# Performance work log

Hardware: AMD Instinct MI355X
Metric: run time of the kernel (lower is better)

## Reference

```python
"""Two-layer hybrid decoder trunk with parallel head groups (Hymba-style).

Each layer is one mixer sub-layer. The normalised residual stream is adaLN-modulated by a
per-sequence conditioning vector c. A single combined input projection feeds two parallel
head groups:
  * group A: RWKV-7 time mixing (8 heads x 64) with data-dependent vector decay and a
    generalised delta-rule state update;
  * group B: forgetting attention, FoX (8 heads x 64): causal softmax attention with a
    cumulative log-forget-gate bias, evaluated over 128-query blocks.
The projection also produces a SiLU gate path of the full mixing width (Mamba-style). Branch
outputs are concatenated over head groups, multiplied by the SiLU gate, and passed through a
single output projection. The residual update is DeepNorm post-LN:
  x <- LN(alpha * x + (1 + gate_c) * sublayer(x)).

Inputs:
  x : (BATCH, SEQ, D_MODEL) float32
  c : (BATCH, D_MODEL) float32
  per-layer parameters stacked on a leading DEPTH axis.
Output:
  (BATCH, SEQ, D_MODEL)
"""
import jax, jax.numpy as jnp
from jax import lax

D_MODEL = 1024
BATCH = 2
SEQ = 16384
DEPTH = 2

HEAD_DIM = 64
RWKV_WIDTH = D_MODEL // 2
FOX_WIDTH = D_MODEL - RWKV_WIDTH
MIX_WIDTH = RWKV_WIDTH + FOX_WIDTH
RWKV_HEADS = RWKV_WIDTH // HEAD_DIM
FOX_HEADS = FOX_WIDTH // HEAD_DIM
DECAY_LORA = 64
ICLR_LORA = 64
Q_BLOCK = 128
LN_EPS = 1e-5
GN_EPS = 64e-5
DEEPNORM_ALPHA = (2 * DEPTH) ** 0.25
DEEPNORM_BETA = (8 * DEPTH) ** -0.25

RW_R0 = 0
RW_K0 = RW_R0 + RWKV_WIDTH
RW_V0 = RW_K0 + RWKV_WIDTH
RW_WD0 = RW_V0 + RWKV_WIDTH
RW_AD0 = RW_WD0 + DECAY_LORA
RW_END = RW_AD0 + ICLR_LORA
FX_Q0 = RW_END
FX_K0 = FX_Q0 + FOX_WIDTH
FX_V0 = FX_K0 + FOX_WIDTH
FX_F0 = FX_V0 + FOX_WIDTH
FX_END = FX_F0 + FOX_HEADS
GATE0 = FX_END
P_TOTAL = GATE0 + MIX_WIDTH


def _layer_norm(x, g, b, eps=LN_EPS):
    x32 = x.astype(jnp.float32)
    mu = jnp.mean(x32, axis=-1, keepdims=True)
    var = jnp.mean(jnp.square(x32 - mu), axis=-1, keepdims=True)
    return ((x32 - mu) * lax.rsqrt(var + eps)).astype(x.dtype) * g + b


def _rwkv7_scan(r, decay, k, v, kk, kka):
    """RWKV-7 recurrence. All inputs (B, T, H, N) float32.
    S_t = S_{t-1} diag(w_t) - (S_{t-1} kk_t)(kk_t*a_t)^T + v_t k_t^T ;  y_t = S_t r_t
    S: (B, H, N_v, N_k)."""
    B, T, H, N = r.shape

    def step(S, inp):
        r_t, w_t, k_t, v_t, kk_t, b_t = inp
        sa = jnp.einsum('bhvk,bhk->bhv', S, kk_t)
        S = (S * w_t[:, :, None, :]
             - sa[..., None] * b_t[:, :, None, :]
             + v_t[..., None] * k_t[:, :, None, :])
        y = jnp.einsum('bhvk,bhk->bhv', S, r_t)
        return S, y

    S0 = jnp.zeros((B, H, N, N), jnp.float32)
    xs = (jnp.moveaxis(r, 1, 0), jnp.moveaxis(decay, 1, 0), jnp.moveaxis(k, 1, 0),
          jnp.moveaxis(v, 1, 0), jnp.moveaxis(kk, 1, 0), jnp.moveaxis(kka, 1, 0))
    _, ys = lax.scan(step, S0, xs)
    return jnp.moveaxis(ys, 0, 1)


def _fox_attention(q, k, v, log_f):
    """Forgetting attention. q,k,v: (B, T, H, D); log_f: (B, T, H) float32.
    logit[t,s] = q_t.k_s/sqrt(D) + sum_{s<j<=t} log f_j, causal; swept in Q_BLOCK query blocks."""
    B, T, H, D = q.shape
    qh = q.transpose(0, 2, 1, 3)
    kh = k.transpose(0, 2, 1, 3)
    vh = v.transpose(0, 2, 1, 3)
    cum = jnp.cumsum(log_f, axis=1).transpose(0, 2, 1)
    key_pos = jnp.arange(T)
    scale = D ** -0.5

    def block(i):
        start = i * Q_BLOCK
        qb = lax.dynamic_slice_in_dim(qh, start, Q_BLOCK, axis=2)
        cb = lax.dynamic_slice_in_dim(cum, start, Q_BLOCK, axis=2)
        s = (jnp.einsum('bhqd,bhkd->bhqk', qb, kh).astype(jnp.float32) * scale
             + cb[..., None] - cum[:, :, None, :])
        q_pos = start + jnp.arange(Q_BLOCK)
        s = jnp.where(q_pos[:, None] >= key_pos[None, :], s, -jnp.inf)
        p = jax.nn.softmax(s, axis=-1)
        return jnp.einsum('bhqk,bhkd->bhqd', p.astype(vh.dtype), vh)

    out = lax.map(block, jnp.arange(T // Q_BLOCK))
    return out.transpose(1, 0, 3, 2, 4).reshape(B, T, H * D)


def _hybrid_layer(x, c, w_ada, b_ada, w_in, rwkv_mix, w0, w_up, a0, a_up, k_k, k_a, r_k,
                  gn_g, gn_b, fox_bf, w_out, ln_g, ln_b):
    B, T, _ = x.shape
    mod = c @ w_ada + b_ada
    shift, scale, gate = jnp.split(mod, 3, axis=-1)
    h = x * (1.0 + scale[:, None, :]) + shift[:, None, :]

    proj = h @ w_in

    rw = proj[..., :RW_END]
    rw_prev = jnp.pad(rw, ((0, 0), (1, 0), (0, 0)))[:, :-1]
    rw = rw + (rw_prev - rw) * rwkv_mix
    hs = (B, T, RWKV_HEADS, HEAD_DIM)
    r = rw[..., RW_R0:RW_K0].astype(jnp.float32)
    k = rw[..., RW_K0:RW_V0].astype(jnp.float32)
    v = rw[..., RW_V0:RW_WD0].astype(jnp.float32)
    w_low = rw[..., RW_WD0:RW_AD0].astype(jnp.float32)
    a_low = rw[..., RW_AD0:RW_END].astype(jnp.float32)
    w_log = -jax.nn.softplus(-(w0 + jnp.tanh(w_low) @ w_up)) - 0.5
    decay = jnp.exp(-jnp.exp(w_log))
    a = jax.nn.sigmoid(a0 + a_low @ a_up)
    kk = (k * k_k).reshape(hs)
    kk = kk / jnp.maximum(jnp.sqrt(jnp.sum(kk * kk, axis=-1, keepdims=True)), 1e-12)
    k = k * (1.0 + (a - 1.0) * k_a)
    r_h, k_h, v_h, a_h = r.reshape(hs), k.reshape(hs), v.reshape(hs), a.reshape(hs)
    y_a = _rwkv7_scan(r_h, decay.reshape(hs), k_h, v_h, kk, kk * a_h)
    mu = jnp.mean(y_a, axis=-1, keepdims=True)
    var = jnp.mean(jnp.square(y_a - mu), axis=-1, keepdims=True)
    y_a = ((y_a - mu) * lax.rsqrt(var + GN_EPS)).reshape(B, T, RWKV_WIDTH) * gn_g + gn_b
    bonus = jnp.sum(r_h * k_h * r_k.reshape(RWKV_HEADS, HEAD_DIM), axis=-1, keepdims=True) * v_h
    y_a = (y_a + bonus.reshape(B, T, RWKV_WIDTH)).astype(x.dtype)

    fs = (B, T, FOX_HEADS, HEAD_DIM)
    q_f = proj[..., FX_Q0:FX_K0].reshape(fs)
    k_f = proj[..., FX_K0:FX_V0].reshape(fs)
    v_f = proj[..., FX_V0:FX_F0].reshape(fs)
    log_f = jax.nn.log_sigmoid(proj[..., FX_F0:FX_END].astype(jnp.float32) + fox_bf)
    y_b = _fox_attention(q_f, k_f, v_f, log_f).astype(x.dtype)

    g_path = jax.nn.silu(proj[..., GATE0:P_TOTAL])
    y = jnp.concatenate([y_a, y_b], axis=-1) * g_path
    out = y @ w_out

    return _layer_norm(DEEPNORM_ALPHA * x + (1.0 + gate[:, None, :]) * out, ln_g, ln_b)


def setup_inputs(seed: int = 0) -> dict:
    key = jax.random.key(seed)
    ks = jax.random.split(key, 24)
    f32 = jnp.float32
    nrm = lambda k, shape, s: (jax.random.normal(k, shape, f32) * s)

    x = jax.random.normal(ks[0], (BATCH, SEQ, D_MODEL), f32)
    c = jax.random.normal(ks[1], (BATCH, D_MODEL), f32)
    emb_ln_g = 1.0 + nrm(ks[2], (D_MODEL,), 0.02)
    emb_ln_b = nrm(ks[3], (D_MODEL,), 0.02)

    w_ada = nrm(ks[4], (DEPTH, D_MODEL, 3 * D_MODEL), 0.1 * D_MODEL ** -0.5)
    b_ada = nrm(ks[5], (DEPTH, 3 * D_MODEL), 0.01)
    col_scale = (jnp.ones((P_TOTAL,), f32)
                 .at[RW_V0:RW_WD0].set(DEEPNORM_BETA)
                 .at[FX_V0:FX_F0].set(DEEPNORM_BETA))
    w_in = nrm(ks[6], (DEPTH, D_MODEL, P_TOTAL), D_MODEL ** -0.5) * col_scale
    rwkv_mix = jax.random.uniform(ks[7], (DEPTH, RW_END), f32)
    w0 = jax.random.uniform(ks[8], (DEPTH, RWKV_WIDTH), f32, -6.0, -1.0)
    w_up = nrm(ks[9], (DEPTH, DECAY_LORA, RWKV_WIDTH), 0.1 * DECAY_LORA ** -0.5)
    a0 = nrm(ks[10], (DEPTH, RWKV_WIDTH), 0.1)
    a_up = nrm(ks[11], (DEPTH, ICLR_LORA, RWKV_WIDTH), 0.1 * ICLR_LORA ** -0.5)
    k_k = 0.85 + nrm(ks[12], (DEPTH, RWKV_WIDTH), 0.02)
    k_a = 1.0 + nrm(ks[13], (DEPTH, RWKV_WIDTH), 0.02)
    r_k = nrm(ks[14], (DEPTH, RWKV_WIDTH), 0.1)
    gn_g = 1.0 + nrm(ks[15], (DEPTH, RWKV_WIDTH), 0.02)
    gn_b = nrm(ks[16], (DEPTH, RWKV_WIDTH), 0.02)
    fox_bf = 3.0 + nrm(ks[17], (DEPTH, FOX_HEADS), 0.5)
    w_out = nrm(ks[18], (DEPTH, MIX_WIDTH, D_MODEL), MIX_WIDTH ** -0.5) * DEEPNORM_BETA
    ln_g = 1.0 + nrm(ks[19], (DEPTH, D_MODEL), 0.02)
    ln_b = nrm(ks[20], (DEPTH, D_MODEL), 0.02)
    return {"x": x, "c": c, "emb_ln_g": emb_ln_g, "emb_ln_b": emb_ln_b,
            "w_ada": w_ada, "b_ada": b_ada, "w_in": w_in, "rwkv_mix": rwkv_mix,
            "w0": w0, "w_up": w_up, "a0": a0, "a_up": a_up, "k_k": k_k, "k_a": k_a,
            "r_k": r_k, "gn_g": gn_g, "gn_b": gn_b, "fox_bf": fox_bf, "w_out": w_out,
            "ln_g": ln_g, "ln_b": ln_b}


def reference(x, c, emb_ln_g, emb_ln_b, w_ada, b_ada, w_in, rwkv_mix, w0, w_up, a0, a_up,
              k_k, k_a, r_k, gn_g, gn_b, fox_bf, w_out, ln_g, ln_b):
    h = _layer_norm(x, emb_ln_g, emb_ln_b)
    for l in range(DEPTH):
        h = _hybrid_layer(h, c, w_ada[l], b_ada[l], w_in[l], rwkv_mix[l], w0[l], w_up[l],
                          a0[l], a_up[l], k_k[l], k_a[l], r_k[l], gn_g[l], gn_b[l],
                          fox_bf[l], w_out[l], ln_g[l], ln_b[l])
    return h
```

## Files before the change

kernel.hip:

```cpp
#include <hip/hip_runtime.h>
#include <cstdio>
#include <cstdint>
namespace pg8 {
#define PG8_LAS __attribute__((address_space(3)))
typedef unsigned short bf16_t;
typedef short bf16x8 __attribute__((ext_vector_type(8)));
typedef float f32x4 __attribute__((ext_vector_type(4)));
typedef unsigned u32x4 __attribute__((ext_vector_type(4)));
constexpr int BM = 256, BK = 64, HALF = 128, HTB = HALF * BK * 2  , STAGE_BYTES = 8 * HTB, NXCD = 8, WGM = 8;

__host__ __device__ __forceinline__ int lds_byte(int r, int c) { const int st = (r >> 4) * 2 + (c >> 5), rr = r & 15, cc = c & 31, ob = rr * 64 + cc * 2; return st * 1024 + (ob ^ (((ob >> 9) & 1) << 5)); }
__host__ __device__ __forceinline__ void stage_rc(int b, int& R, int& C) { const int st = b / 1024, sb = b % 1024, swz = sb ^ (((sb >> 9) & 1) << 5); R = (st >> 1) * 16 + swz / 64; C = (st & 1) * 32 + (swz % 64) / 2; }
__host__ __device__ __forceinline__ int perm32(int rho) { const int n = rho >> 4, i = rho & 15; return 8 * (i >> 2) + 4 * n + (i & 3); }

struct Unit { int pm, pn; };
struct Gemm { const bf16_t* A; const bf16_t* Bt; int M, N, K; };

struct StaticOrder {
    int nM, nN, nwg, G, c;
    __host__ __device__ void init(int M, int N, int G_, int c_) { nM = M / BM; nN = N / BM; nwg = nM * nN; G = G_; c = c_; }
    __host__ __device__ bool next(int i, Unit& u) const {
        const long L = (long)i * G + c; if (L >= nwg) return false;
        int wgid = (int)L; { const int q = nwg / NXCD, r = nwg % NXCD, xcd = wgid % NXCD, off = wgid / NXCD; wgid = (xcd < r ? xcd * (q + 1) : r * (q + 1) + (xcd - r) * q) + off; }
        const int nig = WGM * nN, gid = wgid / nig, fm = gid * WGM, gsz = (nM - fm) < WGM ? (nM - fm) : WGM;
// ... 135 lines not shown
        if (!has_next) break;
#pragma unroll
        for (int a = 0; a < 2; ++a)
#pragma unroll
            for (int b = 0; b < 2; ++b)
#pragma unroll
                for (int m = 0; m < 4; ++m)
#pragma unroll
                    for (int n = 0; n < 2; ++n) acc[a][b][m][n] = (f32x4){0.f, 0.f, 0.f, 0.f};
        cur = nxt; cA = nA; cB = nB; ++ui;
        if constexpr (ALIGN_EPI) { if (wr == 1) PG8_BAR; }
    }
    PG8_WAIT_V(0);
    if constexpr (!ALIGN_EPI) { if (wr == 0) PG8_BAR; }
    PG8_BAR;
    if constexpr (Epi::AFTER_DRAIN) { E.fused(acc, cur, wr, wc, fr, fq, lds, wid, lane); S.done(cur); }
#undef PG8_SA
#undef PG8_SB
#undef PG8_STAGE
#undef PG8_LDA
#undef PG8_LDB
#undef PG8_MMA
#undef PG8_WAIT_V
#undef PG8_WAIT_L
#undef PG8_BAR
#undef PG8_SCHED
}
}
#include <hip/hip_cooperative_groups.h>
namespace cg = cooperative_groups;
#define LAS __attribute__((address_space(3)))
typedef unsigned short bf16;
typedef float f32x4 __attribute__((ext_vector_type(4)));
typedef float f32x2 __attribute__((ext_vector_type(2)));
typedef float f32x16 __attribute__((ext_vector_type(16)));
typedef short bf16x8 __attribute__((ext_vector_type(8)));
typedef short s16x4 __attribute__((ext_vector_type(4)));
typedef unsigned u32x4 __attribute__((ext_vector_type(4)));
typedef unsigned u32x2 __attribute__((ext_vector_type(2)));
typedef __bf16 bf16x2_t __attribute__((ext_vector_type(2)));

constexpr int BATCH = 2, T = 16384, D = 1024, M = BATCH * T, DEPTH = 2;
constexpr int NPROJ = 4352, NSRC = 4232;
constexpr int LDA = 1280, LDV = 512, LDB = 2560;
constexpr float LN_EPS = 1e-5f, GN_EPS = 64e-5f;
constexpr float DN_ALPHA = 1.41421356237f;
constexpr float C2 = 0.125f * 1.4426950408889634f;
constexpr float L2E = 1.4426950408889634f;
constexpr size_t MiB = 1u << 20;
constexpr size_t WS_CTL = 0, CTL_ZERO_BYTES = 1 * MiB;
constexpr size_t WS_WIN = 2 * MiB, WS_WOUT = 20 * MiB, WS_CUM = 24 * MiB, WS_SCS = 25 * MiB, WS_SCN = 30 * MiB;
constexpr size_t WS_XN = WS_SCN, WS_YM = WS_SCN;
constexpr size_t WS_LORA = 29 * MiB;
constexpr size_t WS_PA = 190 * MiB, WS_YA = WS_PA, WS_PV = 270 * MiB, WS_PB = 302 * MiB, WS_VS = 462 * MiB, WS_FS = 494 * MiB, WS_END = 502 * MiB;
constexpr int CW_QUEUE = 64;
constexpr int CW_KMAX = 1024;
constexpr int CW_MOD = 16384;
constexpr int LDS_BYTES = 147456;
#ifndef PROBE_REP
#define PROBE_REP 0
#endif

__device__ __forceinline__ unsigned f2bf(float f) { unsigned u = __builtin_bit_cast(unsigned, f); return (u + 0x7fffu + ((u >> 16) & 1u)) >> 16; }
__device__ __forceinline__ unsigned pk2(float lo, float hi) { return f2bf(lo) | (f2bf(hi) << 16); }
__device__ __forceinline__ float bf2f(unsigned short v) { return __uint_as_float(((unsigned)v) << 16); }
__device__ __forceinline__ float bflo(unsigned w) { return __uint_as_float(w << 16); }
__device__ __forceinline__ float bfhi(unsigned w) { return __uint_as_float(w & 0xffff0000u); }
__device__ __forceinline__ unsigned cvtpk(float lo, float hi) { f32x2 v = {lo, hi}; bf16x2_t b = __builtin_convertvector(v, bf16x2_t); return __builtin_bit_cast(unsigned, b); }
__device__ __forceinline__ float row16_sum(float x) {
    x += __uint_as_float(__builtin_amdgcn_update_dpp(0, __float_as_uint(x), 0xB1, 0xF, 0xF, true));
    x += __uint_as_float(__builtin_amdgcn_update_dpp(0, __float_as_uint(x), 0x4E, 0xF, 0xF, true));
    x += __uint_as_float(__builtin_amdgcn_update_dpp(0, __float_as_uint(x), 0x141, 0xF, 0xF, true));
    x += __uint_as_float(__builtin_amdgcn_update_dpp(0, __float_as_uint(x), 0x140, 0xF, 0xF, true));
    return x;
}
__device__ __forceinline__ float wave_sum(float v) { v = row16_sum(v); v += __shfl_xor(v, 16); v += __shfl_xor(v, 32); return v; }
__device__ __forceinline__ float fast_sigmoid(float x) { return 1.f / (1.f + __expf(-x)); }

struct Args { const float* in[21]; float* out; unsigned char* ws; };

struct EpiProj {
    static constexpr bool PERM = true, AFTER_DRAIN = false;
    bf16 *PA, *PVb, *PB;
    __device__ __forceinline__ void operator()(const pg8::f32x4 (&acc)[2][2][4][2], const pg8::Unit& u, int wr, int wc, int fr, int fq) const {
        const int row0 = u.pm * 256 + wr * 64 + fr; const int pn = u.pn;
        bf16* base; int ldc, colt; float sc = 1.f; bool act = false;
        if (pn < 4) { base = PA; ldc = LDA; colt = pn * 256; }
        else if (pn < 6) { base = PVb; ldc = LDV; colt = (pn - 4) * 256; }
        else if (pn == 6) { base = PA; ldc = LDA; colt = 1024; }
        else { base = PB; ldc = LDB; colt = (pn - 7) * 256; if (pn < 9) sc = C2; if (pn >= 13) act = true; }
        const int col0 = colt + wc * 32 + 8 * fq;
#pragma unroll
        for (int ai = 0; ai < 2; ++ai)
#pragma unroll
            for (int m = 0; m < 4; ++m) { bf16* rowp = base + (size_t)(row0 + ai * 128 + m * 16) * ldc + col0;
#pragma unroll
                for (int bj = 0; bj < 2; ++bj) { pg8::f32x4 v0 = acc[ai][bj][m][0], v1 = acc[ai][bj][m][1];
                    if (act) {
#pragma unroll
                        for (int e = 0; e < 4; ++e) { v0[e] = v0[e] * fast_sigmoid(v0[e]); v1[e] = v1[e] * fast_sigmoid(v1[e]); } }
                    v0 = v0 * sc; v1 = v1 * sc; u32x4 w; w.x = cvtpk(v0[0], v0[1]); w.y = cvtpk(v0[2], v0[3]); w.z = cvtpk(v1[0], v1[1]); w.w = cvtpk(v1[2], v1[3]);
                    *(u32x4*)(rowp + bj * 128) = w; } }
    }
};
struct EpiOut {
    static constexpr bool PERM = false, AFTER_DRAIN = false;
    float* hz; const float* modl;
// ... 189 lines not shown
            __syncthreads();
#pragma unroll 1
            for (int g = 0; g < 4; ++g) {
                const int tl0 = g * 8, mg = m0 + 32 * tr + tl0, tg = t0 + 32 * tr + tl0;
                float cr[8], ck[8], cv[8];
#pragma unroll
                for (int tt = 0; tt < 8; ++tt) { cr[tt] = bf2f(PA[(size_t)(mg + tt) * LDA + c]); ck[tt] = bf2f(PA[(size_t)(mg + tt) * LDA + 512 + c]); cv[tt] = bf2f(PV[(size_t)(mg + tt) * LDV + c]); }
                float rr[8], kkr[8], kp[8], vv[8], av[8], omw[8], red[32];
#pragma unroll
                for (int tt = 0; tt < 8; ++tt) {
                    const float prr = tt ? cr[tt - 1] : pr, prk = tt ? ck[tt - 1] : pk, prv = tt ? cv[tt - 1] : pv;
                    const float r = cr[tt] + (prr - cr[tt]) * mix_r, k = ck[tt] + (prk - ck[tt]) * mix_k; vv[tt] = cv[tt] + (prv - cv[tt]) * mix_v;
                    const float wl = w0c + bf2f(CL[(tl0 + tt) * 1024 + c]), al = a0c + bf2f(CL[(tl0 + tt) * 1024 + 512 + c]);
                    const float z = -wl; const float sp = fmaxf(z, 0.f) + __logf(1.f + __expf(-fabsf(z)));
                    const float e = __expf(-sp - 0.5f); omw[tt] = 1.f - __expf(-e);
                    av[tt] = fast_sigmoid(al);
                    kkr[tt] = k * kkc; kp[tt] = k * (1.f + (av[tt] - 1.f) * kac); rr[tt] = r;
                    red[tt] = kkr[tt] * kkr[tt]; red[8 + tt] = kkr[tt] * av[tt] * r; red[16 + tt] = kp[tt] * r; red[24 + tt] = r * kp[tt] * rkc;
                }
                pr = cr[7]; pk = ck[7]; pv = cv[7];
#pragma unroll
                for (int i = 0; i < 32; ++i) red[i] = row16_sum(red[i]);
#pragma unroll
                for (int o = 16; o < 64; o <<= 1) {
#pragma unroll
                    for (int i = 0; i < 32; ++i) red[i] += __shfl_xor(red[i], o); }
#pragma unroll
                for (int tt = 0; tt < 8; ++tt) {
                    const float inv = 1.f / fmaxf(sqrtf(red[tt]), 1e-12f);
                    const float kk = kkr[tt] * inv, bbv = kk * av[tt], wr = (1.f - omw[tt]) * rr[tt];
                    bf16* rec = SCN + ((size_t)bh * T + tg + tt) * 320 + lane;
                    rec[0] = (bf16)f2bf(kk); rec[64] = (bf16)f2bf(wr); rec[128] = (bf16)f2bf(omw[tt]); rec[192] = (bf16)f2bf(bbv); rec[256] = (bf16)f2bf(kp[tt]);
                    VS[(size_t)(mg + tt) * 512 + c] = (bf16)f2bf(vv[tt]);
                    if (lane == 0) { f32x4 sc = {red[8 + tt] * inv, red[16 + tt], red[24 + tt], 0.f}; *(f32x4*)(SCS + ((size_t)bh * T + tg + tt) * 4) = sc; }
                }
            }
            __syncthreads();
        }
    }
    __syncthreads();
}

__device__ __forceinline__ float dppf(float x, const int ctrl_sel) {
    unsigned u = __float_as_uint(x), r;
    if (ctrl_sel == 0) r = __builtin_amdgcn_update_dpp(0, u, 0xB1, 0xF, 0xF, true);
    else if (ctrl_sel == 1) r = __builtin_amdgcn_update_dpp(0, u, 0x4E, 0xF, 0xF, true);
    else r = __builtin_amdgcn_update_dpp(0, u, 0x141, 0xF, 0xF, true);
    return __uint_as_float(r);
}
__device__ __forceinline__ float red8(float x) { x += dppf(x, 0); x += dppf(x, 1); x += dppf(x, 2); return x; }
constexpr int SC_CH = 32, SC_STEP = 1024, SC_BUF = SC_CH * SC_STEP, SC_VOFF = 2 * SC_BUF, SC_SOFF = SC_VOFF + 2 * SC_CH * 64 * 4, SC_ROWB = SC_SOFF + 2 * SC_CH * 16;
constexpr int NSEG = 16, SEGLEN = T / NSEG;
typedef float f32x4m __attribute__((ext_vector_type(4)));
template <bool PASSC> __device__ __forceinline__ void scan_task(const Args& a, LAS unsigned char* lds, int bh, int seg, int tid, int lane, int wave) {
    const int b = bh >> 3, h = bh & 7;
    const int t0 = seg * SEGLEN;
    const bf16* SCN = (const bf16*)(a.ws + WS_SCN) + ((size_t)bh * T + t0) * 320;
    const float* SCS = (const float*)(a.ws + WS_SCS) + ((size_t)bh * T + t0) * 4;
    const bf16* VS = (const bf16*)(a.ws + WS_VS) + ((size_t)b * T + t0) * 512 + h * 64;
    float* YA = (float*)(a.ws + WS_YA) + ((size_t)b * T + t0) * 512 + h * 64;
    float* FSb = (float*)(a.ws + WS_FS) + (size_t)bh * NSEG * 128 * 64;
    constexpr int NCH = SEGLEN / SC_CH;
    const int n16 = lane & 15, g = lane >> 4;
    const bool ident = !PASSC && wave >= 4;
    const bool active = PASSC ? (wave < 4) : true;
    const int row = 16 * (wave & 3) + n16;
    f32x4 Sf[4];
#pragma unroll
    for (int i = 0; i < 4; ++i) Sf[i] = (f32x4){0.f, 0.f, 0.f, 0.f};
    __syncthreads();
    if constexpr (PASSC) {
        LAS float* rowb = (LAS float*)(lds + SC_ROWB);
        const int crow_ = tid >> 3, kq = (tid & 7) * 8;
        f32x4 c0 = {0.f, 0.f, 0.f, 0.f}, c1 = c0;
        LAS float* pbuf = (LAS float*)lds;
        f32x4 pr0, pr1;
        if (seg > 0) { const float* Pk = FSb + ((size_t)0 * 128 + 64 + crow_) * 64 + kq; pr0 = *(const f32x4*)Pk; pr1 = *(const f32x4*)(Pk + 4); }
        for (int k = 0; k < seg; ++k) {
            const float* Uk = FSb + ((size_t)k * 128 + crow_) * 64 + kq;
            f32x4 a0 = *(const f32x4*)Uk, a1 = *(const f32x4*)(Uk + 4);
            *(LAS f32x4*)(rowb + crow_ * 64 + kq) = c0; *(LAS f32x4*)(rowb + crow_ * 64 + kq + 4) = c1;
            *(LAS f32x4*)(pbuf + crow_ * 64 + kq) = pr0; *(LAS f32x4*)(pbuf + crow_ * 64 + kq + 4) = pr1;
            __syncthreads();
            if (k + 1 < seg) { const float* Pn = FSb + ((size_t)(k + 1) * 128 + 64 + crow_) * 64 + kq; pr0 = *(const f32x4*)Pn; pr1 = *(const f32x4*)(Pn + 4); }
#pragma unroll 4
            for (int jj = 0; jj < 64; ++jj) { const float sj = rowb[crow_ * 64 + jj]; a0 += *(const LAS f32x4*)(pbuf + jj * 64 + kq) * sj; a1 += *(const LAS f32x4*)(pbuf + jj * 64 + kq + 4) * sj; }
            c0 = a0; c1 = a1;
            __syncthreads();
        }
        *(LAS f32x4*)(rowb + crow_ * 64 + kq) = c0; *(LAS f32x4*)(rowb + crow_ * 64 + kq + 4) = c1;
        __syncthreads();
        if (active) {
#pragma unroll
            for (int t4 = 0; t4 < 4; ++t4) Sf[t4] = *(const LAS f32x4*)(rowb + row * 64 + 16 * t4 + 4 * g);
        }
    } else if (ident) {
#pragma unroll
        for (int i = 0; i < 4; ++i)
#pragma unroll
            for (int e = 0; e < 4; ++e) Sf[i][e] = (16 * i + 4 * g + e == row) ? 1.f : 0.f;
    }
    u32x4 mreg[2], breg, kreg; u32x4 vreg = {0u, 0u, 0u, 0u}; f32x4 sreg;
    auto gload = [&](int c) {
        const u32x4* src = (const u32x4*)(SCN + (size_t)c * SC_CH * 320);
        { const int st = tid / 24, q = tid - st * 24; mreg[0] = src[st * 40 + q]; }
        if (tid < 256) { const int jj = 512 + tid, st = jj / 24, q = jj - st * 24; mreg[1] = src[st * 40 + q];
            const int s2 = tid >> 3, e8 = tid & 7; breg = src[s2 * 40 + 24 + e8]; kreg = src[s2 * 40 + 32 + e8]; }
        if (tid < 256) vreg = *(const u32x4*)(VS + (size_t)(c * SC_CH + (tid >> 3)) * 512 + (tid & 7) * 8);
        else if (tid < 288) sreg = *(const f32x4*)(SCS + (size_t)(c * SC_CH + (tid - 256)) * 4);
    };
    auto lwrite = [&](int c) {
        LAS unsigned char* bp = lds + (c & 1) * SC_BUF;
#pragma unroll
        for (int i = 0; i < 2; ++i) { const int jj = tid + 512 * i;
            if (jj < 768) { const int st = jj / 24, q = jj - st * 24, arr = q >> 3, e8 = q & 7; const u32x4 w = mreg[i];
                LAS unsigned char* d = bp + st * SC_STEP;
                if (arr < 2) { *(LAS u32x4*)(d + 256 + arr * 128 + e8 * 16) = w; }
                else { f32x4 lo, hi;
                    lo[0] = bflo(w.x); lo[1] = bfhi(w.x); lo[2] = bflo(w.y); lo[3] = bfhi(w.y); hi[0] = bflo(w.z); hi[1] = bfhi(w.z); hi[2] = bflo(w.w); hi[3] = bfhi(w.w);
                    lo = 1.0f - lo; hi = 1.0f - hi;
                    LAS f32x4* df = (LAS f32x4*)(d + e8 * 32); df[0] = lo; df[1] = hi; } } }
        if (tid < 256) { const int s2 = tid >> 3, e8 = tid & 7; LAS u32x4* d = (LAS u32x4*)(bp + s2 * SC_STEP + 512 + e8 * 64);
            const unsigned bw[4] = {breg.x, breg.y, breg.z, breg.w}, kw[4] = {kreg.x, kreg.y, kreg.z, kreg.w};
#pragma unroll
            for (int pq = 0; pq < 4; ++pq) { const unsigned blo = bw[pq] & 0xffffu, bhi = bw[pq] >> 16, klo = kw[pq] & 0xffffu, khi = kw[pq] >> 16;
                u32x4 o; o.x = klo | (blo << 16); o.y = blo; o.z = khi | (bhi << 16); o.w = bhi; d[pq] = o; } }
        if (tid < 256) { const u32x4 w = vreg; f32x4 lo, hi;
            lo[0] = bflo(w.x); lo[1] = bfhi(w.x); lo[2] = bflo(w.y); lo[3] = bfhi(w.y); hi[0] = bflo(w.z); hi[1] = bfhi(w.z); hi[2] = bflo(w.w); hi[3] = bfhi(w.w);
            LAS f32x4* d = (LAS f32x4*)(lds + SC_VOFF + (c & 1) * (SC_CH * 64 * 4) + tid * 32); d[0] = lo; d[1] = hi; }
        else if (tid < 288) { *(LAS f32x4*)(lds + SC_SOFF + (c & 1) * (SC_CH * 16) + (tid - 256) * 16) = sreg; }
    };
    gload(0); lwrite(0); gload(1);
    __syncthreads();
    LAS float* ybuf = (LAS float*)(lds + SC_ROWB + 16384);
    auto yflush = [&](int c) { const f32x4 yv = *(const LAS f32x4*)(ybuf + (c & 1) * (SC_CH * 64) + tid * 4);
        *(f32x4*)(YA + (size_t)(c * SC_CH + (tid >> 4)) * 512 + (tid & 15) * 4) = yv; };
    for (int c = 0; c < NCH; ++c) {
        if constexpr (PASSC) { if (c > 0) yflush(c - 1); }
        if (c + 1 < NCH) lwrite(c + 1);
        if (c + 2 < NCH) gload(c + 2);
        if (active) {
            const LAS unsigned char* bp = lds + (c & 1) * SC_BUF;
            const LAS float* vb = (const LAS float*)(lds + SC_VOFF + (c & 1) * (SC_CH * 64 * 4)) + row;
            const LAS float* sb = (const LAS float*)(lds + SC_SOFF + (c & 1) * (SC_CH * 16));
#define SC_DECL(X) u32x2 X##a0, X##a1, X##a2, X##a3, X##r0, X##r1, X##r2, X##r3; float X##v; f32x2 X##s
#define SC_LD(X, sidx) do { const LAS unsigned char* p_ = bp + (sidx) * SC_STEP + 256 + g * 8; \
                X##a0 = *(const LAS u32x2*)(p_); X##a1 = *(const LAS u32x2*)(p_ + 32); X##a2 = *(const LAS u32x2*)(p_ + 64); X##a3 = *(const LAS u32x2*)(p_ + 96); \
                if constexpr (PASSC) { X##r0 = *(const LAS u32x2*)(p_ + 128); X##r1 = *(const LAS u32x2*)(p_ + 160); X##r2 = *(const LAS u32x2*)(p_ + 192); X##r3 = *(const LAS u32x2*)(p_ + 224); X##s = *(const LAS f32x2*)(sb + (sidx) * 4); } \
                X##v = ident ? 0.f : vb[(sidx) * 64]; } while (0)
#define SC_STEPM(X, Y, sidx, ldnext) do { const LAS unsigned char* p_ = bp + (sidx) * SC_STEP; \
                const f32x4 w0_ = *(const LAS f32x4*)(p_ + g * 16), w1_ = *(const LAS f32x4*)(p_ + 64 + g * 16), w2_ = *(const LAS f32x4*)(p_ + 128 + g * 16), w3_ = *(const LAS f32x4*)(p_ + 192 + g * 16); \
                const s16x4 f0_ = *(const LAS s16x4*)(p_ + 512 + n16 * 8), f1_ = *(const LAS s16x4*)(p_ + 640 + n16 * 8), f2_ = *(const LAS s16x4*)(p_ + 768 + n16 * 8), f3_ = *(const LAS s16x4*)(p_ + 896 + n16 * 8); \
                if (ldnext) SC_LD(Y, (sidx) + 1); \
                u32x4 sb0, sb1; \
                sb0.x = cvtpk(Sf[0][0], Sf[0][1]); sb0.y = cvtpk(Sf[0][2], Sf[0][3]); sb0.z = cvtpk(Sf[1][0], Sf[1][1]); sb0.w = cvtpk(Sf[1][2], Sf[1][3]); \
                sb1.x = cvtpk(Sf[2][0], Sf[2][1]); sb1.y = cvtpk(Sf[2][2], Sf[2][3]); sb1.z = cvtpk(Sf[3][0], Sf[3][1]); sb1.w = cvtpk(Sf[3][2], Sf[3][3]); \
                const bf16x8 B0 = __builtin_bit_cast(bf16x8, sb0), B1 = __builtin_bit_cast(bf16x8, sb1); \
                const bf16x8 A0 = __builtin_bit_cast(bf16x8, (u32x4){X##a0.x, X##a0.y, X##a1.x, X##a1.y}), A1 = __builtin_bit_cast(bf16x8, (u32x4){X##a2.x, X##a2.y, X##a3.x, X##a3.y}); \
                f32x4m acc = {0.f, 0.f, 0.f, 0.f}, accy = {0.f, 0.f, 0.f, 0.f}; \
                acc = __builtin_amdgcn_mfma_f32_16x16x32_bf16(A0, B0, acc, 0, 0, 0); \
                if constexpr (PASSC) { const bf16x8 R0 = __builtin_bit_cast(bf16x8, (u32x4){X##r0.x, X##r0.y, X##r1.x, X##r1.y}); accy = __builtin_amdgcn_mfma_f32_16x16x32_bf16(R0, B0, accy, 0, 0, 0); } \
                acc = __builtin_amdgcn_mfma_f32_16x16x32_bf16(A1, B1, acc, 0, 0, 0); \
                if constexpr (PASSC) { const bf16x8 R1 = __builtin_bit_cast(bf16x8, (u32x4){X##r2.x, X##r2.y, X##r3.x, X##r3.y}); accy = __builtin_amdgcn_mfma_f32_16x16x32_bf16(R1, B1, accy, 0, 0, 0); } \
                const f32x4 c0_ = Sf[0] * w0_, c1_ = Sf[1] * w1_, c2_ = Sf[2] * w2_, c3_ = Sf[3] * w3_; \
                const float sa = acc[0]; \
                const unsigned sahi = f2bf(sa); const float salo = sa - __uint_as_float(sahi << 16); \
                u32x2 bu; bu.x = (__float_as_uint(X##v) >> 16) | ((sahi ^ 0x8000u) << 16); bu.y = f2bf(-salo); \
                if (g != 0) { bu.x = 0u; bu.y = 0u; } \
                const s16x4 Bu = __builtin_bit_cast(s16x4, bu); \
                Sf[0] = __builtin_amdgcn_mfma_f32_16x16x16bf16_1k(f0_, Bu, c0_, 0, 0, 0); Sf[1] = __builtin_amdgcn_mfma_f32_16x16x16bf16_1k(f1_, Bu, c1_, 0, 0, 0); \
                Sf[2] = __builtin_amdgcn_mfma_f32_16x16x16bf16_1k(f2_, Bu, c2_, 0, 0, 0); Sf[3] = __builtin_amdgcn_mfma_f32_16x16x16bf16_1k(f3_, Bu, c3_, 0, 0, 0); \
                if constexpr (PASSC) { const float y = accy[0] - sa * X##s.x + X##v * X##s.y; ybuf[(c & 1) * (SC_CH * 64) + (sidx) * 64 + row] = y; } } while (0)
            SC_DECL(oA); SC_DECL(oB);
            SC_LD(oA, 0);
#pragma unroll 1
            for (int s = 0; s < SC_CH; s += 2) {
                SC_STEPM(oA, oB, s, true);
                __builtin_amdgcn_sched_barrier(0);
                SC_STEPM(oB, oA, s + 1, (s + 2 < SC_CH));
                __builtin_amdgcn_sched_barrier(0);
            }
#undef SC_DECL
#undef SC_LD
#undef SC_STEPM
        }
        __syncthreads();
    }
    if constexpr (PASSC) yflush(NCH - 1);
    if constexpr (!PASSC) { float* fp = FSb + ((size_t)seg * 128 + (ident ? 64 : 0) + row) * 64 + 4 * g;
#pragma unroll
        for (int t4 = 0; t4 < 4; ++t4) *(f32x4*)(fp + 16 * t4) = Sf[t4]; }
}

typedef short v4i16_t __attribute__((ext_vector_type(4)));
__device__ __forceinline__ s16x4 vtr(const LAS unsigned char* p) { return __builtin_bit_cast(s16x4, __builtin_amdgcn_ds_read_tr16_b64_v4i16((LAS v4i16_t*)p)); }
constexpr int AT_KS = 0, AT_VS = 9216, AT_BIAS = 18432, AT_WSF = 18688, AT_FLAG = 19712, AT_TASK = 140000;
__device__ __forceinline__ void attn_unit(const Args& a, LAS unsigned char* lds, int l, int bh, int qb, int tid, int lane, int wid) {
    const int b = bh >> 3, h = bh & 7, r32 = lane & 31, hi = lane >> 5;
    const int q0 = qb * 256;
    bf16* PB = (bf16*)(a.ws + WS_PB);
    const float* cumh = (const float*)(a.ws + WS_CUM) + (size_t)bh * T;
    const float kmax = ((const float*)(a.ws + WS_CTL))[CW_KMAX + 16 * l + bh];
    const size_t rowbase = (size_t)b * T;
    const bf16* Qp = PB + (rowbase + q0 + wid * 32 + r32) * LDB + h * 64;
    bf16x8 qr[4]; float qs = 0.f;
#pragma unroll
    for (int d0 = 0; d0 < 4; ++d0) { const u32x4 w = *(const u32x4*)(Qp + d0 * 16 + hi * 8); qr[d0] = __builtin_bit_cast(bf16x8, w);
        qs += bflo(w.x) * bflo(w.x) + bfhi(w.x) * bfhi(w.x) + bflo(w.y) * bflo(w.y) + bfhi(w.y) * bfhi(w.y) + bflo(w.z) * bflo(w.z) + bfhi(w.z) * bfhi(w.z) + bflo(w.w) * bflo(w.w) + bfhi(w.w) * bfhi(w.w); }
    qs += __shfl_xor(qs, 32);
    const float qbound = sqrtf(qs) * kmax * 1.01f + 0.01f;
    const float ref = cumh[q0 + 255];
    const int srow = tid >> 3, sch = tid & 7;
    const bf16* Kg = PB + rowbase * LDB + 512 + h * 64 + sch * 8; const bf16* Vg = Kg + 512;
    LAS unsigned char* Ks = lds + AT_KS; LAS unsigned char* Vs = lds + AT_VS; LAS float* biasL = (LAS float*)(lds + AT_BIAS);
    LAS float* wsf = (LAS float*)(lds + AT_WSF) + wid * 32; volatile LAS unsigned* flag = (volatile LAS unsigned*)(lds + AT_FLAG);
    if (tid < 3) flag[tid] = 0u;
    float m = -INFINITY, lsum = 0.f; f32x16 o0 = {}, o1 = {};
    u32x4 kreg, vreg; float breg = 0.f, bnx = 0.f;
    int j = qb * 4 + 3;
    { kreg = *(const u32x4*)(Kg + (size_t)(64 * j + srow) * LDB); vreg = *(const u32x4*)(Vg + (size_t)(64 * j + srow) * LDB);
      if (tid < 64) breg = (ref - cumh[64 * j + tid]) * L2E; bnx = j > 0 ? (ref - cumh[64 * j - 1]) * L2E : 0.f; }
    const int q4 = (lane & 15) >> 2, p4 = lane & 3, blk = (lane >> 4) & 1;
    const int qrow = q0 + wid * 32 + r32;
    int it = 0;
    __syncthreads();
    for (;;) {
        *(LAS u32x4*)(Ks + srow * 144 + sch * 16) = kreg; *(LAS u32x4*)(Vs + srow * 144 + sch * 16) = vreg; if (tid < 64) biasL[tid] = breg;
        const float bnx_cur = bnx;
        __syncthreads();
        if (j > 0) { const int jn = j - 1;
            kreg = *(const u32x4*)(Kg + (size_t)(64 * jn + srow) * LDB); vreg = *(const u32x4*)(Vg + (size_t)(64 * jn + srow) * LDB);
            if (tid < 64) breg = (ref - cumh[64 * jn + tid]) * L2E; bnx = jn > 0 ? (ref - cumh[64 * jn - 1]) * L2E : 0.f; }
        if (64 * j <= q0 + 32 * wid + 31) {
            f32x16 p0 = {}, p1 = {};
#pragma unroll
            for (int d0 = 0; d0 < 4; ++d0) {
                const bf16x8 k0 = *(const LAS bf16x8*)(Ks + r32 * 144 + d0 * 32 + hi * 16);
                const bf16x8 k1 = *(const LAS bf16x8*)(Ks + (32 + r32) * 144 + d0 * 32 + hi * 16);
                p0 = __builtin_amdgcn_mfma_f32_32x32x16_bf16(k0, qr[d0], p0, 0, 0, 0);
                p1 = __builtin_amdgcn_mfma_f32_32x32x16_bf16(k1, qr[d0], p1, 0, 0, 0); }
#pragma unroll
            for (int g = 0; g < 4; ++g) { const f32x4 b0 = *(const LAS f32x4*)(biasL + 8 * g + 4 * hi), b1 = *(const LAS f32x4*)(biasL + 32 + 8 * g + 4 * hi);
#pragma unroll
                for (int e = 0; e < 4; ++e) { p0[4 * g + e] += b0[e]; p1[4 * g + e] += b1[e]; } }
// ... 7 lines not shown
            const float mnew = fmaxf(m, mx); const float f = __builtin_amdgcn_exp2f(m - mnew); m = mnew;
            float rs = 0.f;
#pragma unroll
            for (int r = 0; r < 16; ++r) { p0[r] = __builtin_amdgcn_exp2f(p0[r] - mnew); p1[r] = __builtin_amdgcn_exp2f(p1[r] - mnew); rs += p0[r] + p1[r]; }
            lsum = lsum * f + rs;
            if (__any(f != 1.f)) {
                if (hi == 0) wsf[r32] = f;
                asm volatile("s_waitcnt lgkmcnt(0)" ::: "memory");
#pragma unroll
                for (int r = 0; r < 16; ++r) { const float fr = wsf[crow(r, hi)]; o0[r] *= fr; o1[r] *= fr; }
            }
            u32x4 pw[4];
            pw[0] = (u32x4){cvtpk(p0[0], p0[1]), cvtpk(p0[2], p0[3]), cvtpk(p0[4], p0[5]), cvtpk(p0[6], p0[7])};
            pw[1] = (u32x4){cvtpk(p0[8], p0[9]), cvtpk(p0[10], p0[11]), cvtpk(p0[12], p0[13]), cvtpk(p0[14], p0[15])};
            pw[2] = (u32x4){cvtpk(p1[0], p1[1]), cvtpk(p1[2], p1[3]), cvtpk(p1[4], p1[5]), cvtpk(p1[6], p1[7])};
            pw[3] = (u32x4){cvtpk(p1[8], p1[9]), cvtpk(p1[10], p1[11]), cvtpk(p1[12], p1[13]), cvtpk(p1[14], p1[15])};
#pragma unroll
            for (int s = 0; s < 4; ++s) { const int kvb = 16 * (s & 1) + 32 * (s >> 1);
                const LAS unsigned char* va = Vs + (kvb + 4 * hi + q4) * 144 + (16 * blk + 4 * p4) * 2;
                const s16x4 l0 = vtr(va), h0 = vtr(va + 8 * 144), l1 = vtr(va + 64), h1 = vtr(va + 8 * 144 + 64);
                const bf16x8 vf0 = {l0[0], l0[1], l0[2], l0[3], h0[0], h0[1], h0[2], h0[3]}, vf1 = {l1[0], l1[1], l1[2], l1[3], h1[0], h1[1], h1[2], h1[3]};
                const bf16x8 pa = __builtin_bit_cast(bf16x8, pw[s]);
                o0 = __builtin_amdgcn_mfma_f32_32x32x16_bf16(pa, vf0, o0, 0, 0, 0);
                o1 = __builtin_amdgcn_mfma_f32_32x32x16_bf16(pa, vf1, o1, 0, 0, 0); }
        }
        if (j == 0) break;
        const bool need = (qbound + bnx_cur > m - 40.f);
        if (tid == 0) flag[(it + 1) % 3] = 0u;
        if (__any(need) && lane == 0) flag[it % 3] = 1u;
        __syncthreads();
        const unsigned cont = flag[it % 3];
        if (!cont) break;
        --j; ++it;
    }
    lsum += __shfl_xor(lsum, 32);
    if (hi == 0) wsf[r32] = 1.f / lsum;
    asm volatile("s_waitcnt lgkmcnt(0)" ::: "memory");
    bf16* Ow = (bf16*)(a.ws + WS_PV) + (rowbase + q0 + wid * 32) * LDV + h * 64 + r32;
#pragma unroll
    for (int r = 0; r < 16; ++r) { const float inv = wsf[crow(r, hi)]; bf16* op = Ow + (size_t)crow(r, hi) * LDV;
        op[0] = (bf16)f2bf(o0[r] * inv); op[32] = (bf16)f2bf(o1[r] * inv); }
    __syncthreads();
}
__device__ __forceinline__ void p3a_phase(const Args& a, LAS unsigned char* lds, int l, int tid, int lane, int wave) {
    unsigned* ctr = (unsigned*)(a.ws + WS_CTL) + CW_QUEUE + 64 * l;
    volatile LAS unsigned* task = (volatile LAS unsigned*)(lds + AT_TASK);
    for (;;) {
        __syncthreads();
        if (tid == 0) task[0] = atomicAdd(ctr, 1u);
        __syncthreads();
        const unsigned tk = task[0];
        if (tk >= 240u + 1024u) break;
        int t2 = tid; asm volatile("" : "+v"(t2)); const int lane2 = t2 & 63;
        if (tk < 240u) { scan_task<false>(a, lds, (int)(tk / 15u), (int)(tk % 15u), t2, lane2, wave); }
        else { const unsigned u = tk - 240u; attn_unit(a, lds, l, (int)(u & 15), 63 - (int)(u >> 4), t2, lane2, wave); }
    }
}
__device__ __forceinline__ void p3b_phase(const Args& a, LAS unsigned char* lds, int l, int tid, int lane, int wave) {
    unsigned* ctr = (unsigned*)(a.ws + WS_CTL) + CW_QUEUE + 512 + 64 * l;
    volatile LAS unsigned* task = (volatile LAS unsigned*)(lds + AT_TASK);
    for (;;) {
        __syncthreads();
        if (tid == 0) task[0] = atomicAdd(ctr, 1u);
        __syncthreads();
        const unsigned tk = task[0];
        if (tk >= 256u) break;
        scan_task<true>(a, lds, (int)(tk >> 4), (int)(tk & 15), tid, lane, wave);
    }
}

__device__ __forceinline__ float red16m(float x) {
    x += __uint_as_float(__builtin_amdgcn_update_dpp(0, __float_as_uint(x), 0xB1, 0xF, 0xF, true));
    x += __uint_as_float(__builtin_amdgcn_update_dpp(0, __float_as_uint(x), 0x4E, 0xF, 0xF, true));
    x += __uint_as_float(__builtin_amdgcn_update_dpp(0, __float_as_uint(x), 0x141, 0xF, 0xF, true));
    x += __uint_as_float(__builtin_amdgcn_update_dpp(0, __float_as_uint(x), 0x140, 0xF, 0xF, true));
    return x;
}
__device__ __forceinline__ void merge_phase(const Args& a, int l, int tid, int lane, int wave, int G) {
    const float* YA = (const float*)(a.ws + WS_YA); const bf16* VS = (const bf16*)(a.ws + WS_VS); const bf16* PB = (const bf16*)(a.ws + WS_PB);
    const bf16* PVo = (const bf16*)(a.ws + WS_PV);
    const float* SCS = (const float*)(a.ws + WS_SCS); bf16* YM = (bf16*)(a.ws + WS_YM);
    const int hd = 4 * (wave & 1) + (lane >> 4), c0 = hd * 64 + 4 * (lane & 15), tsub = wave >> 1;
    const f32x4 gg = *(const f32x4*)(a.in[15] + l * 512 + c0), gb = *(const f32x4*)(a.in[16] + l * 512 + c0);
    constexpr int MT = 4;
    for (int mb = blockIdx.x * (4 * MT); mb < M; mb += G * (4 * MT)) {
        f32x4 ya[MT]; u32x2 vv[MT], g1[MT], g2[MT], yb[MT]; float rkr[MT], mean[MT], var[MT];
#pragma unroll
        for (int u = 0; u < MT; ++u) { const int m = mb + 4 * u + tsub; const int b = m >= T ? 1 : 0, t = m - b * T;
            ya[u] = *(const f32x4*)(YA + (size_t)m * 512 + c0); vv[u] = *(const u32x2*)(VS + (size_t)m * 512 + c0);
            g1[u] = *(const u32x2*)(PB + (size_t)m * LDB + 1536 + c0); g2[u] = *(const u32x2*)(PB + (size_t)m * LDB + 2048 + c0);
            yb[u] = *(const u32x2*)(PVo + (size_t)m * LDV + c0);
            rkr[u] = SCS[((size_t)(b * 8 + hd) * T + t) * 4 + 2]; }
#pragma unroll
        for (int u = 0; u < MT; ++u) mean[u] = red16m((ya[u][0] + ya[u][1]) + (ya[u][2] + ya[u][3])) * (1.f / 64.f);
#pragma unroll
        for (int u = 0; u < MT; ++u) { const f32x4 d = ya[u] - mean[u]; var[u] = red16m((d[0] * d[0] + d[1] * d[1]) + (d[2] * d[2] + d[3] * d[3])) * (1.f / 64.f); }
#pragma unroll
        for (int u = 0; u < MT; ++u) { const int m = mb + 4 * u + tsub; const float rs = rsqrtf(var[u] + GN_EPS);
            f32x4 v4 = {bflo(vv[u].x), bfhi(vv[u].x), bflo(vv[u].y), bfhi(vv[u].y)};
            f32x4 ga = {bflo(g1[u].x), bfhi(g1[u].x), bflo(g1[u].y), bfhi(g1[u].y)}, gbv = {bflo(g2[u].x), bfhi(g2[u].x), bflo(g2[u].y), bfhi(g2[u].y)};
            f32x4 y2 = {bflo(yb[u].x), bfhi(yb[u].x), bflo(yb[u].y), bfhi(yb[u].y)};
            const f32x4 yn = ((ya[u] - mean[u]) * rs * gg + gb + v4 * rkr[u]) * ga; const f32x4 yo = y2 * gbv;
            u32x2 o1 = {pk2(yn[0], yn[1]), pk2(yn[2], yn[3])}, o2 = {pk2(yo[0], yo[1]), pk2(yo[2], yo[3])};
            *(u32x2*)(YM + (size_t)m * D + c0) = o1; *(u32x2*)(YM + (size_t)m * D + 512 + c0) = o2; }
    }
}

#ifndef N_LAUNCH_MODE
#define N_LAUNCH_MODE 1
#endif
template <int MASK, bool COOP> __device__ __forceinline__ void run_phases(const Args& a, LAS unsigned char* lds, int l0, int l1) {
    const int G = gridDim.x;
#define LAUNDER() int tid = threadIdx.x; asm volatile("" : "+v"(tid)); const int lane = tid & 63, wave = __builtin_amdgcn_readfirstlane(tid >> 6); (void)lane; (void)wave
    float* hbuf = a.out;
    const float* mod = (const float*)(a.ws + WS_CTL) + CW_MOD;
    bf16* XN = (bf16*)(a.ws + WS_XN);
#define GSYNC() do { if constexpr (COOP) cg::this_grid().sync(); } while (0)
    if constexpr (MASK & 1) { LAUNDER(); p0a(a, lds, tid, lane, wave, G); GSYNC(); }
    if constexpr (MASK & 2) { LAUNDER(); ln_rows(a.in[0], a.in[2], a.in[3], hbuf, XN, mod, lane, wave, G); GSYNC(); }
#pragma unroll 1
// ... 65 lines not shown
```

Baseline: 3.398 ms.

## Compute segment initial states once via last-finisher chain; split MFMA accumulations

The chained prefix over segment states (state carry across 16 segments) was previously recomputed by every pass-C scan task, redundantly running up to 15 64x64 matmul steps per task. Now the last pass-A segment task for each batch-head, detected through an atomic counter, computes all segment initial states once and stores them in a new workspace region, and pass-C tasks just load their state. The scan inner step also splits the dependent MFMA accumulations into independent ones and drops the hi/lo bf16 split of the delta term, which shortens the dependency chain but lowers precision of that term.

```diff
diff --git a/kernel.hip b/kernel.hip
--- a/kernel.hip
+++ b/kernel.hip
@@ -211,7 +211,7 @@
 constexpr size_t WS_WIN = 2 * MiB, WS_WOUT = 20 * MiB, WS_CUM = 24 * MiB, WS_SCS = 25 * MiB, WS_SCN = 30 * MiB;
 constexpr size_t WS_XN = WS_SCN, WS_YM = WS_SCN;
 constexpr size_t WS_LORA = 29 * MiB;
-constexpr size_t WS_PA = 190 * MiB, WS_YA = WS_PA, WS_PV = 270 * MiB, WS_PB = 302 * MiB, WS_VS = 462 * MiB, WS_FS = 494 * MiB, WS_END = 502 * MiB;
+constexpr size_t WS_PA = 190 * MiB, WS_YA = WS_PA, WS_PV = 270 * MiB, WS_PB = 302 * MiB, WS_VS = 462 * MiB, WS_FS = 494 * MiB, WS_SI = 502 * MiB, WS_END = 506 * MiB;
 constexpr int CW_QUEUE = 64;
 constexpr int CW_KMAX = 1024;
 constexpr int CW_MOD = 16384;
@@ -507,7 +507,7 @@
 constexpr int SC_CH = 32, SC_STEP = 1024, SC_BUF = SC_CH * SC_STEP, SC_VOFF = 2 * SC_BUF, SC_SOFF = SC_VOFF + 2 * SC_CH * 64 * 4, SC_ROWB = SC_SOFF + 2 * SC_CH * 16;
 constexpr int NSEG = 16, SEGLEN = T / NSEG;
 typedef float f32x4m __attribute__((ext_vector_type(4)));
-template <bool PASSC> __device__ __forceinline__ void scan_task(const Args& a, LAS unsigned char* lds, int bh, int seg, int tid, int lane, int wave) {
+template <bool PASSC> __device__ __forceinline__ void scan_task(const Args& a, LAS unsigned char* lds, int bh, int seg, int tid, int lane, int wave, unsigned* cntp) {
     const int b = bh >> 3, h = bh & 7;
     const int t0 = seg * SEGLEN;
     const bf16* SCN = (const bf16*)(a.ws + WS_SCN) + ((size_t)bh * T + t0) * 320;
@@ -525,30 +525,9 @@
     for (int i = 0; i < 4; ++i) Sf[i] = (f32x4){0.f, 0.f, 0.f, 0.f};
     __syncthreads();
     if constexpr (PASSC) {
-        LAS float* rowb = (LAS float*)(lds + SC_ROWB);
-        const int crow_ = tid >> 3, kq = (tid & 7) * 8;
-        f32x4 c0 = {0.f, 0.f, 0.f, 0.f}, c1 = c0;
-        LAS float* pbuf = (LAS float*)lds;
-        f32x4 pr0, pr1;
-        if (seg > 0) { const float* Pk = FSb + ((size_t)0 * 128 + 64 + crow_) * 64 + kq; pr0 = *(const f32x4*)Pk; pr1 = *(const f32x4*)(Pk + 4); }
-        for (int k = 0; k < seg; ++k) {
-            const float* Uk = FSb + ((size_t)k * 128 + crow_) * 64 + kq;
-            f32x4 a0 = *(const f32x4*)Uk, a1 = *(const f32x4*)(Uk + 4);
-            *(LAS f32x4*)(rowb + crow_ * 64 + kq) = c0; *(LAS f32x4*)(rowb + crow_ * 64 + kq + 4) = c1;
-            *(LAS f32x4*)(pbuf + crow_ * 64 + kq) = pr0; *(LAS f32x4*)(pbuf + crow_ * 64 + kq + 4) = pr1;
-            __syncthreads();
-            if (k + 1 < seg) { const float* Pn = FSb + ((size_t)(k + 1) * 128 + 64 + crow_) * 64 + kq; pr0 = *(const f32x4*)Pn; pr1 = *(const f32x4*)(Pn + 4); }
-#pragma unroll 4
-            for (int jj = 0; jj < 64; ++jj) { const float sj = rowb[crow_ * 64 + jj]; a0 += *(const LAS f32x4*)(pbuf + jj * 64 + kq) * sj; a1 += *(const LAS f32x4*)(pbuf + jj * 64 + kq + 4) * sj; }
-            c0 = a0; c1 = a1;
-            __syncthreads();
-        }
-        *(LAS f32x4*)(rowb + crow_ * 64 + kq) = c0; *(LAS f32x4*)(rowb + crow_ * 64 + kq + 4) = c1;
-        __syncthreads();
-        if (active) {
-#pragma unroll
-            for (int t4 = 0; t4 < 4; ++t4) Sf[t4] = *(const LAS f32x4*)(rowb + row * 64 + 16 * t4 + 4 * g);
-        }
+        if (active && seg > 0) { const float* SIp = (const float*)(a.ws + WS_SI) + ((size_t)(bh * NSEG + seg) * 64 + row) * 64 + 4 * g;
+#pragma unroll
+            for (int t4 = 0; t4 < 4; ++t4) Sf[t4] = *(const f32x4*)(SIp + 16 * t4); }
     } else if (ident) {
 #pragma unroll
         for (int i = 0; i < 4; ++i)
@@ -612,20 +591,19 @@
                 sb1.x = cvtpk(Sf[2][0], Sf[2][1]); sb1.y = cvtpk(Sf[2][2], Sf[2][3]); sb1.z = cvtpk(Sf[3][0], Sf[3][1]); sb1.w = cvtpk(Sf[3][2], Sf[3][3]); \
                 const bf16x8 B0 = __builtin_bit_cast(bf16x8, sb0), B1 = __builtin_bit_cast(bf16x8, sb1); \
                 const bf16x8 A0 = __builtin_bit_cast(bf16x8, (u32x4){X##a0.x, X##a0.y, X##a1.x, X##a1.y}), A1 = __builtin_bit_cast(bf16x8, (u32x4){X##a2.x, X##a2.y, X##a3.x, X##a3.y}); \
-                f32x4m acc = {0.f, 0.f, 0.f, 0.f}, accy = {0.f, 0.f, 0.f, 0.f}; \
-                acc = __builtin_amdgcn_mfma_f32_16x16x32_bf16(A0, B0, acc, 0, 0, 0); \
-                if constexpr (PASSC) { const bf16x8 R0 = __builtin_bit_cast(bf16x8, (u32x4){X##r0.x, X##r0.y, X##r1.x, X##r1.y}); accy = __builtin_amdgcn_mfma_f32_16x16x32_bf16(R0, B0, accy, 0, 0, 0); } \
-                acc = __builtin_amdgcn_mfma_f32_16x16x32_bf16(A1, B1, acc, 0, 0, 0); \
-                if constexpr (PASSC) { const bf16x8 R1 = __builtin_bit_cast(bf16x8, (u32x4){X##r2.x, X##r2.y, X##r3.x, X##r3.y}); accy = __builtin_amdgcn_mfma_f32_16x16x32_bf16(R1, B1, accy, 0, 0, 0); } \
+                const f32x4m z4 = {0.f, 0.f, 0.f, 0.f}; f32x4m accy0 = z4, accy1 = z4; \
+                const f32x4m acc0 = __builtin_amdgcn_mfma_f32_16x16x32_bf16(A0, B0, z4, 0, 0, 0); \
+                const f32x4m acc1 = __builtin_amdgcn_mfma_f32_16x16x32_bf16(A1, B1, z4, 0, 0, 0); \
+                if constexpr (PASSC) { const bf16x8 R0 = __builtin_bit_cast(bf16x8, (u32x4){X##r0.x, X##r0.y, X##r1.x, X##r1.y}); accy0 = __builtin_amdgcn_mfma_f32_16x16x32_bf16(R0, B0, z4, 0, 0, 0); \
+                    const bf16x8 R1 = __builtin_bit_cast(bf16x8, (u32x4){X##r2.x, X##r2.y, X##r3.x, X##r3.y}); accy1 = __builtin_amdgcn_mfma_f32_16x16x32_bf16(R1, B1, z4, 0, 0, 0); } \
                 const f32x4 c0_ = Sf[0] * w0_, c1_ = Sf[1] * w1_, c2_ = Sf[2] * w2_, c3_ = Sf[3] * w3_; \
-                const float sa = acc[0]; \
-                const unsigned sahi = f2bf(sa); const float salo = sa - __uint_as_float(sahi << 16); \
-                u32x2 bu; bu.x = (__float_as_uint(X##v) >> 16) | ((sahi ^ 0x8000u) << 16); bu.y = f2bf(-salo); \
+                const float sa = acc0[0] + acc1[0]; \
+                u32x2 bu; bu.x = (__float_as_uint(X##v) >> 16) | (cvtpk(0.f, -sa) & 0xffff0000u); bu.y = 0u; \
                 if (g != 0) { bu.x = 0u; bu.y = 0u; } \
                 const s16x4 Bu = __builtin_bit_cast(s16x4, bu); \
                 Sf[0] = __builtin_amdgcn_mfma_f32_16x16x16bf16_1k(f0_, Bu, c0_, 0, 0, 0); Sf[1] = __builtin_amdgcn_mfma_f32_16x16x16bf16_1k(f1_, Bu, c1_, 0, 0, 0); \
                 Sf[2] = __builtin_amdgcn_mfma_f32_16x16x16bf16_1k(f2_, Bu, c2_, 0, 0, 0); Sf[3] = __builtin_amdgcn_mfma_f32_16x16x16bf16_1k(f3_, Bu, c3_, 0, 0, 0); \
-                if constexpr (PASSC) { const float y = accy[0] - sa * X##s.x + X##v * X##s.y; ybuf[(c & 1) * (SC_CH * 64) + (sidx) * 64 + row] = y; } } while (0)
+                if constexpr (PASSC) { const float y = (accy0[0] + accy1[0]) - sa * X##s.x + X##v * X##s.y; ybuf[(c & 1) * (SC_CH * 64) + (sidx) * 64 + row] = y; } } while (0)
             SC_DECL(oA); SC_DECL(oB);
             SC_LD(oA, 0);
 #pragma unroll 1
@@ -644,7 +622,36 @@
     if constexpr (PASSC) yflush(NCH - 1);
     if constexpr (!PASSC) { float* fp = FSb + ((size_t)seg * 128 + (ident ? 64 : 0) + row) * 64 + 4 * g;
 #pragma unroll
-        for (int t4 = 0; t4 < 4; ++t4) *(f32x4*)(fp + 16 * t4) = Sf[t4]; }
+        for (int t4 = 0; t4 < 4; ++t4) *(f32x4*)(fp + 16 * t4) = Sf[t4];
+        volatile LAS unsigned* lastf = (volatile LAS unsigned*)(lds + 140064);
+        __threadfence();
+        __syncthreads();
+        if (tid == 0) lastf[0] = atomicAdd(cntp, 1u);
+        __syncthreads();
+        if (lastf[0] == (unsigned)(NSEG - 2)) {
+            __threadfence();
+            LAS float* rowb = (LAS float*)(lds + SC_ROWB);
+            LAS float* pbuf = (LAS float*)lds;
+            float* SIb = (float*)(a.ws + WS_SI) + (size_t)bh * NSEG * 64 * 64;
+            const int crow_ = tid >> 3, kq = (tid & 7) * 8;
+            f32x4 c0 = {0.f, 0.f, 0.f, 0.f}, c1 = c0, pr0, pr1;
+            { const float* Pk = FSb + ((size_t)0 * 128 + 64 + crow_) * 64 + kq; pr0 = __builtin_nontemporal_load((const f32x4*)Pk); pr1 = __builtin_nontemporal_load((const f32x4*)(Pk + 4)); }
+            for (int k = 0; k < NSEG - 1; ++k) {
+                const float* Uk = FSb + ((size_t)k * 128 + crow_) * 64 + kq;
+                f32x4 a0 = __builtin_nontemporal_load((const f32x4*)Uk), a1 = __builtin_nontemporal_load((const f32x4*)(Uk + 4));
+                *(LAS f32x4*)(rowb + crow_ * 64 + kq) = c0; *(LAS f32x4*)(rowb + crow_ * 64 + kq + 4) = c1;
+                *(LAS f32x4*)(pbuf + crow_ * 64 + kq) = pr0; *(LAS f32x4*)(pbuf + crow_ * 64 + kq + 4) = pr1;
+                __syncthreads();
+                if (k + 2 < NSEG) { const float* Pn = FSb + ((size_t)(k + 1) * 128 + 64 + crow_) * 64 + kq; pr0 = __builtin_nontemporal_load((const f32x4*)Pn); pr1 = __builtin_nontemporal_load((const f32x4*)(Pn + 4)); }
+                if (k > 0) {
+#pragma unroll 4
+                    for (int jj = 0; jj < 64; ++jj) { const float sj = rowb[crow_ * 64 + jj]; a0 += *(const LAS f32x4*)(pbuf + jj * 64 + kq) * sj; a1 += *(const LAS f32x4*)(pbuf + jj * 64 + kq + 4) * sj; } }
+                c0 = a0; c1 = a1;
+                float* sp_ = SIb + ((size_t)(k + 1) * 64 + crow_) * 64 + kq; *(f32x4*)sp_ = c0; *(f32x4*)(sp_ + 4) = c1;
+                __syncthreads();
+            }
+        }
+    }
 }
 
 typedef short v4i16_t __attribute__((ext_vector_type(4)));
@@ -758,7 +765,7 @@
         const unsigned tk = task[0];
         if (tk >= 240u + 1024u) break;
         int t2 = tid; asm volatile("" : "+v"(t2)); const int lane2 = t2 & 63;
-        if (tk < 240u) { scan_task<false>(a, lds, (int)(tk / 15u), (int)(tk % 15u), t2, lane2, wave); }
+        if (tk < 240u) { scan_task<false>(a, lds, (int)(tk / 15u), (int)(tk % 15u), t2, lane2, wave, (unsigned*)(a.ws + WS_CTL) + CW_QUEUE + 2048 + 64 * l + (tk / 15u)); }
         else { const unsigned u = tk - 240u; attn_unit(a, lds, l, (int)(u & 15), 63 - (int)(u >> 4), t2, lane2, wave); }
     }
 }
@@ -771,7 +778,7 @@
         __syncthreads();
         const unsigned tk = task[0];
         if (tk >= 256u) break;
-        scan_task<true>(a, lds, (int)(tk >> 4), (int)(tk & 15), tid, lane, wave);
+        scan_task<true>(a, lds, (int)(tk >> 4), (int)(tk & 15), tid, lane, wave, nullptr);
     }
 }
 
```

Measured after the change: 3.362 ms. About the same (-1.0%).
